# Kernel tuning notes

Measured on AMD Instinct MI355X. Metric: run time of the kernel, lower is better.

## Reference

```python
import jax, jax.numpy as jnp
from jax import lax
import numpy as np

D_MODEL = 4096
BATCH = 4
SEQ = 2048
DEPTH = 1
DEC_BATCH = 32
DEC_SEQ = 1
PAST_LEN = 8192

HEAD_DIM = 128
N_GROUPS_A = 3
HEADS_PER_GROUP = 8
N_HEADS_A = N_GROUPS_A * HEADS_PER_GROUP
WINDOWS = (128, 512, 2048)
DILATIONS = (1, 4, 16)
QBLOCK = 128
A_OUT = HEADS_PER_GROUP * HEAD_DIM
QKV_WIDTH = 3 * N_HEADS_A * HEAD_DIM
POOL_WINDOWS = (2, 4, 8, 16)
N_POOL_GROUPS = len(POOL_WINDOWS)
POOL_WIDTH = D_MODEL // 2
POOL_GROUP_WIDTH = POOL_WIDTH // N_POOL_GROUPS
POOL_OUT_GROUP = D_MODEL // N_POOL_GROUPS
POOL_HIST = max(POOL_WINDOWS) - 1
IN_WIDTH = QKV_WIDTH + POOL_WIDTH + 2 * D_MODEL
D_FF = -((-8 * D_MODEL) // (3 * 256)) * 256
RMS_EPS = 1e-6
ALIBI_MAX_EXP = 8.0


def rms_norm(x, g):
    xf = x.astype(jnp.float32)
    y = xf * lax.rsqrt(jnp.mean(xf * xf, axis=-1, keepdims=True) + RMS_EPS)
    return (y * g.astype(jnp.float32)).astype(x.dtype)


def alibi_slopes():
    s = np.array([2.0 ** (-ALIBI_MAX_EXP * (i + 1) / N_HEADS_A) for i in range(N_HEADS_A)], dtype=np.float32)
    return jnp.asarray(s.reshape(N_GROUPS_A, HEADS_PER_GROUP))


def project_inputs(h, w_in):
    b, t, _ = h.shape
    z = jnp.einsum('btd,de->bte', h, w_in)
    qkv = z[..., :QKV_WIDTH].reshape(b, t, 3, N_GROUPS_A, HEADS_PER_GROUP, HEAD_DIM)
    u = z[..., QKV_WIDTH:QKV_WIDTH + POOL_WIDTH]
    gates = z[..., QKV_WIDTH + POOL_WIDTH:].reshape(b, t, 2, D_MODEL)
    return qkv[:, :, 0], qkv[:, :, 1], qkv[:, :, 2], u, gates


def dilated_band_attention(q, k, v, dil, band, slopes):
    b, s_len, h, dh = q.shape
    n_sub = s_len // dil
    n_blk = -(-n_sub // QBLOCK)
    l_pad = n_blk * QBLOCK

    def to_sub(a):
        a = a.reshape(b, n_sub, dil, h, dh).transpose(0, 2, 1, 3, 4)
        return jnp.pad(a, ((0, 0), (0, 0), (0, l_pad - n_sub), (0, 0), (0, 0)))

    def windows(a):
        a = jnp.pad(a, ((0, 0), (0, 0), (QBLOCK, 0), (0, 0), (0, 0)))
        a = a.reshape(b, dil, n_blk + 1, QBLOCK, h, dh)
        return jnp.concatenate([a[:, :, :-1], a[:, :, 1:]], axis=3)

    qb = to_sub(q).reshape(b, dil, n_blk, QBLOCK, h, dh)
    kw = windows(to_sub(k))
    vw = windows(to_sub(v))
    scores = jnp.einsum('brnqhd,brnkhd->brnhqk', qb, kw,
                        preferred_element_type=jnp.float32) * (HEAD_DIM ** -0.5)
    q_idx = jnp.arange(QBLOCK)
    k_idx = jnp.arange(2 * QBLOCK) - QBLOCK
    delta = q_idx[:, None] - k_idx[None, :]
    k_sub = (jnp.arange(n_blk) * QBLOCK)[:, None, None] + k_idx[None, None, :]
    valid = (delta >= 0) & (delta <= band) & (k_sub >= 0)
    bias = -slopes[:, None, None] * (dil * delta).astype(jnp.float32)[None]
    scores = jnp.where(valid[None, None, :, None], scores + bias[None, None, None], -jnp.inf)
    m = jnp.max(scores, axis=-1)
    p = jnp.exp(scores - m[..., None])
    den = jnp.sum(p, axis=-1)
    num = jnp.einsum('brnhqk,brnkhd->brnqhd', p, vw.astype(jnp.float32))

    def from_sub(a):
        a = a.reshape((b, dil, l_pad) + a.shape[4:])[:, :, :n_sub]
        a = jnp.moveaxis(a, 1, 2)
        return a.reshape((b, s_len) + a.shape[3:])

    return from_sub(num), from_sub(jnp.swapaxes(m, 3, 4)), from_sub(jnp.swapaxes(den, 3, 4))


def dilated_cached_attention(q, k_new, v_new, k_buf, v_buf, dil, band, slopes):
    bd, t_new, h, dh = q.shape
    l_buf = k_buf.shape[1]
    kf = jnp.concatenate([k_buf, k_new.astype(k_buf.dtype)], axis=1)
    vf = jnp.concatenate([v_buf, v_new.astype(v_buf.dtype)], axis=1)
    steps = jnp.arange(band + 1)
    idx = l_buf + jnp.arange(t_new)[:, None] - dil * steps[None, :]
    valid = idx >= 0
    flat = jnp.clip(idx, 0).reshape(-1)
    kg = jnp.take(kf, flat, axis=1).reshape(bd, t_new, band + 1, h, dh)
    vg = jnp.take(vf, flat, axis=1).reshape(bd, t_new, band + 1, h, dh)
    scores = jnp.einsum('bthd,btkhd->bthk', q, kg,
                        preferred_element_type=jnp.float32) * (HEAD_DIM ** -0.5)
    scores = scores - (slopes[:, None] * (dil * steps).astype(jnp.float32)[None, :])[None, None]
    scores = jnp.where(valid[None, :, None, :], scores, -jnp.inf)
    m = jnp.max(scores, axis=-1)
    p = jnp.exp(scores - m[..., None])
    den = jnp.sum(p, axis=-1)
    num = jnp.einsum('bthk,btkhd->bthd', p, vg.astype(jnp.float32))
    return num, m, den, kf[:, t_new:], vf[:, t_new:]


def multi_scale_pool(u_hist, u_new, start_pos):
    b, t_new, _ = u_new.shape
    u = jnp.concatenate([u_hist.astype(jnp.float32), u_new.astype(jnp.float32)], axis=1)
    cs = jnp.concatenate([jnp.zeros((b, 1, POOL_WIDTH), jnp.float32), jnp.cumsum(u, axis=1)], axis=1)
    pos = start_pos + jnp.arange(t_new)
    un = u_new.astype(jnp.float32)
    outs = []
    for g, w in enumerate(POOL_WINDOWS):
        sl = slice(g * POOL_GROUP_WIDTH, (g + 1) * POOL_GROUP_WIDTH)
        tot = cs[:, POOL_HIST + 1:, sl] - cs[:, POOL_HIST + 1 - w:POOL_HIST + 1 - w + t_new, sl]
        cnt = jnp.minimum(w, pos + 1).astype(jnp.float32)
        outs.append(tot / cnt[None, :, None] - un[..., sl])
    return jnp.stack(outs, axis=2)


def finish_layer(x, attn_parts, pooled, gates, w_up_attn, w_pool_map, pool_scale, w_out,
                 norm_ffn, w_ffn_gate, w_ffn_up, w_ffn_down):
    b, t, _ = x.shape
    num = jnp.stack([p[0] for p in attn_parts])
    m = jnp.stack([p[1] for p in attn_parts])
    den = jnp.stack([p[2] for p in attn_parts])
    e = jnp.exp(m - jnp.max(m, axis=0, keepdims=True))
    attn = jnp.sum(e[..., None] * num, axis=0) / jnp.sum(e * den, axis=0)[..., None]
    a = jnp.einsum('bte,ed->btd', attn.reshape(b, t, A_OUT).astype(x.dtype), w_up_attn)
    pb = jnp.einsum('btgc,gce->btge', pooled.astype(x.dtype), w_pool_map).reshape(b, t, D_MODEL) * pool_scale
    mix = jax.nn.sigmoid(gates[:, :, 0]) * a + jax.nn.sigmoid(gates[:, :, 1]) * pb
    x = x + jnp.einsum('btd,de->bte', mix, w_out)
    hf = rms_norm(x, norm_ffn)
    ff = jax.nn.silu(jnp.einsum('btd,df->btf', hf, w_ffn_gate)) * jnp.einsum('btd,df->btf', hf, w_ffn_up)
    return x + jnp.einsum('btf,fd->btd', ff, w_ffn_down)


def setup_inputs(seed: int = 0) -> dict:
    key = jax.random.key(seed)
    ks = jax.random.split(key, 20)
    f32 = jnp.float32

    def nrm(k, shape, scale=1.0):
        return jax.random.normal(k, shape, f32) * scale

    def cache_shape(w):
        return (DEPTH, DEC_BATCH, min(w, PAST_LEN), HEADS_PER_GROUP, HEAD_DIM)

    return {
        'x_prompt': nrm(ks[0], (BATCH, SEQ, D_MODEL)),
        'x_sample': nrm(ks[1], (DEC_BATCH, DEC_SEQ, D_MODEL)),
        'cache_k_w128': nrm(ks[2], cache_shape(WINDOWS[0])),
        'cache_v_w128': nrm(ks[3], cache_shape(WINDOWS[0])),
        'cache_k_w512': nrm(ks[4], cache_shape(WINDOWS[1])),
        'cache_v_w512': nrm(ks[5], cache_shape(WINDOWS[1])),
        'cache_k_w2048': nrm(ks[6], cache_shape(WINDOWS[2])),
        'cache_v_w2048': nrm(ks[7], cache_shape(WINDOWS[2])),
        'state_pool': nrm(ks[8], (DEPTH, DEC_BATCH, POOL_HIST, POOL_WIDTH)),
        'norm_mix': 1.0 + nrm(ks[9], (DEPTH, D_MODEL), 0.02),
        'w_in': nrm(ks[10], (DEPTH, D_MODEL, IN_WIDTH), D_MODEL ** -0.5),
        'w_up_attn': nrm(ks[11], (DEPTH, A_OUT, D_MODEL), A_OUT ** -0.5),
        'w_pool_map': nrm(ks[12], (DEPTH, N_POOL_GROUPS, POOL_GROUP_WIDTH, POOL_OUT_GROUP), POOL_GROUP_WIDTH ** -0.5),
        'pool_scale': 1.0 + nrm(ks[13], (DEPTH, D_MODEL), 0.02),
        'w_out': nrm(ks[14], (DEPTH, D_MODEL, D_MODEL), D_MODEL ** -0.5),
        'norm_ffn': 1.0 + nrm(ks[15], (DEPTH, D_MODEL), 0.02),
        'w_ffn_gate': nrm(ks[16], (DEPTH, D_MODEL, D_FF), D_MODEL ** -0.5),
        'w_ffn_up': nrm(ks[17], (DEPTH, D_MODEL, D_FF), D_MODEL ** -0.5),
        'w_ffn_down': nrm(ks[18], (DEPTH, D_FF, D_MODEL), D_FF ** -0.5),
        'norm_final': 1.0 + nrm(ks[19], (D_MODEL,), 0.02),
    }


def reference(x_prompt, x_sample, cache_k_w128, cache_v_w128, cache_k_w512, cache_v_w512,
              cache_k_w2048, cache_v_w2048, state_pool, norm_mix, w_in, w_up_attn, w_pool_map,
              pool_scale, w_out, norm_ffn, w_ffn_gate, w_ffn_up, w_ffn_down, norm_final):
    slopes = alibi_slopes()
    k_caches = (cache_k_w128, cache_k_w512, cache_k_w2048)
    v_caches = (cache_v_w128, cache_v_w512, cache_v_w2048)
    xp, xs = x_prompt, x_sample
    n_prompt, seq_len = x_prompt.shape[0], x_prompt.shape[1]
    kp_out = [[] for _ in WINDOWS]
    vp_out = [[] for _ in WINDOWS]
    ksm_out = [[] for _ in WINDOWS]
    vsm_out = [[] for _ in WINDOWS]
    pool_p_out, pool_s_out = [], []
    for l in range(DEPTH):
        hp = rms_norm(xp, norm_mix[l])
        hs = rms_norm(xs, norm_mix[l])
        qp, kp, vp, up, gp = project_inputs(hp, w_in[l])
        qs, ksm, vsm, us, gs = project_inputs(hs, w_in[l])
        parts_p, parts_s = [], []
        for g in range(N_GROUPS_A):
            dil = DILATIONS[g]
            band = WINDOWS[g] // dil
            parts_p.append(dilated_band_attention(qp[:, :, g], kp[:, :, g], vp[:, :, g], dil, band, slopes[g]))
            num, m, den, kb, vb = dilated_cached_attention(
                qs[:, :, g], ksm[:, :, g], vsm[:, :, g], k_caches[g][l], v_caches[g][l], dil, band, slopes[g])
            parts_s.append((num, m, den))
            rows = min(WINDOWS[g], seq_len)
            kp_out[g].append(kp[:, seq_len - rows:, g])
            vp_out[g].append(vp[:, seq_len - rows:, g])
            ksm_out[g].append(kb)
            vsm_out[g].append(vb)
        pooled_p = multi_scale_pool(jnp.zeros((n_prompt, POOL_HIST, POOL_WIDTH), up.dtype), up, 0)
        pooled_s = multi_scale_pool(state_pool[l], us, PAST_LEN)
        pool_p_out.append(up[:, seq_len - POOL_HIST:])
        pool_s_out.append(jnp.concatenate([state_pool[l], us.astype(state_pool.dtype)], axis=1)[:, -POOL_HIST:])
        xp = finish_layer(xp, parts_p, pooled_p, gp, w_up_attn[l], w_pool_map[l], pool_scale[l], w_out[l],
                          norm_ffn[l], w_ffn_gate[l], w_ffn_up[l], w_ffn_down[l])
        xs = finish_layer(xs, parts_s, pooled_s, gs, w_up_attn[l], w_pool_map[l], pool_scale[l], w_out[l],
                          norm_ffn[l], w_ffn_gate[l], w_ffn_up[l], w_ffn_down[l])
    y_prompt = rms_norm(xp, norm_final)
    y_sample = rms_norm(xs, norm_final)
    return (y_prompt, y_sample,
            jnp.stack(kp_out[0]), jnp.stack(vp_out[0]), jnp.stack(kp_out[1]), jnp.stack(vp_out[1]),
            jnp.stack(kp_out[2]), jnp.stack(vp_out[2]), jnp.stack(pool_p_out),
            jnp.stack(ksm_out[0]), jnp.stack(vsm_out[0]), jnp.stack(ksm_out[1]), jnp.stack(vsm_out[1]),
            jnp.stack(ksm_out[2]), jnp.stack(vsm_out[2]), jnp.stack(pool_s_out))
```

## Files before the change

### kernel.hip

```cpp
#include <hip/hip_runtime.h>
#include <cstdio>
#include <cstdint>
#include <cmath>
namespace pg8 {
#define PG8_LAS __attribute__((address_space(3)))
typedef unsigned short bf16_t;
typedef short bf16x8 __attribute__((ext_vector_type(8)));
typedef float f32x4 __attribute__((ext_vector_type(4)));
typedef unsigned u32x4 __attribute__((ext_vector_type(4)));
constexpr int BM = 256, BK = 64, HALF = 128, HTB = HALF * BK * 2  , STAGE_BYTES = 8 * HTB, NXCD = 8, WGM = 8;

__host__ __device__ __forceinline__ int lds_byte(int r, int c) { const int st = (r >> 4) * 2 + (c >> 5), rr = r & 15, cc = c & 31, ob = rr * 64 + cc * 2; return st * 1024 + (ob ^ (((ob >> 9) & 1) << 5)); }
__host__ __device__ __forceinline__ void stage_rc(int b, int& R, int& C) { const int st = b / 1024, sb = b % 1024, swz = sb ^ (((sb >> 9) & 1) << 5); R = (st >> 1) * 16 + swz / 64; C = (st & 1) * 32 + (swz % 64) / 2; }
__host__ __device__ __forceinline__ int perm32(int rho) { const int n = rho >> 4, i = rho & 15; return 8 * (i >> 2) + 4 * n + (i & 3); }

struct Unit { int pm, pn; };
struct Gemm { const bf16_t* A; const bf16_t* Bt; int K, lda, ashift; size_t astride; };

struct StaticOrder {
    int nM, nN, nwg, G, c;
    __host__ __device__ void init(int M, int N, int G_, int c_) { nM = M / BM; nN = N / BM; nwg = nM * nN; G = G_; c = c_; }
    __host__ __device__ bool next(int i, Unit& u) const {
        const long L = (long)i * G + c; if (L >= nwg) return false;
        int wgid = (int)L; { const int q = nwg / NXCD, r = nwg % NXCD, xcd = wgid % NXCD, off = wgid / NXCD; wgid = (xcd < r ? xcd * (q + 1) : r * (q + 1) + (xcd - r) * q) + off; }
        const int nig = WGM * nN, gid = wgid / nig, fm = gid * WGM, gsz = (nM - fm) < WGM ? (nM - fm) : WGM;
        u.pm = fm + ((wgid % nig) % gsz); u.pn = (wgid % nig) / gsz; return true;
    }
    __device__ __forceinline__ void a_ready(const Unit&) const {}
    __device__ __forceinline__ void done(const Unit&) const {}
};

typedef float f32x2_cv __attribute__((ext_vector_type(2))); typedef __bf16 bf16x2_cv __attribute__((ext_vector_type(2)));
__device__ __forceinline__ unsigned cvt_pk_bf16(float lo, float hi) { const f32x2_cv v = {lo, hi}; const bf16x2_cv b = __builtin_convertvector(v, bf16x2_cv); return __builtin_bit_cast(unsigned, b); }
typedef float f32x2 __attribute__((ext_vector_type(2)));

struct NoBg { __device__ __forceinline__ void step() {} __device__ __forceinline__ void flush() {} };
template <class Epi, class Sched, bool ALIGN_EPI = false, bool SP2 = false, class Bg = NoBg>
__device__ __forceinline__ void gemm_phase(PG8_LAS unsigned char* lds, const Gemm g, const Sched& S, const Epi& E, Bg& bg) {
    const int tid = threadIdx.x, wid = __builtin_amdgcn_readfirstlane(tid >> 6), lane = tid & 63, wr = wid >> 2, wc = wid & 3, fr = lane & 15, fq = lane >> 4;
    const int K = g.K, nt = K / BK, lda = g.lda;
    unsigned voffA[2], voffB[2];
#pragma unroll
    for (int i = 0; i < 2; ++i) { int R, C; stage_rc(tid * 16 + i * 8192, R, C); const int Rb = Epi::PERM ? ((R & ~31) + perm32(R & 31)) : R;
        voffA[i] = (unsigned)(R * lda + C) * 2u; voffB[i] = (unsigned)(Rb * K + C) * 2u; }
    const size_t kstep = (size_t)(BK * 2);
    const size_t hsB = (size_t)HALF * K * 2, hsA = (size_t)HALF * lda * 2;
    const size_t tsB = 2 * hsB, tsA = 2 * hsA;
    const unsigned ldsw = (unsigned)wid * 1024u;
    const int aoff = lds_byte(wr * 64 + fr, fq * 8), boff = lds_byte(wc * 32 + fr, fq * 8);
#define PG8_SA(b, h) (((b) * 2 + (h)) * HTB)
#define PG8_SB(b, h) ((4 + (b) * 2 + (h)) * HTB)
#define PG8_STAGE(bufoff, gbase, voff) do { _Pragma("unroll") for (int _i = 0; _i < 2; ++_i) \
        __builtin_amdgcn_global_load_lds((const unsigned*)((const char*)(gbase) + (voff)[_i]), (PG8_LAS unsigned*)(lds + (bufoff) + ldsw + _i * 8192), 16, 0, 0); } while (0)
#define PG8_LDA(dst, b, h) do { _Pragma("unroll") for (int m = 0; m < 4; ++m) _Pragma("unroll") for (int k = 0; k < 2; ++k) dst[m][k] = *(const PG8_LAS bf16x8*)(lds + PG8_SA(b, h) + aoff + m * 2048 + k * 1024); } while (0)
#define PG8_LDB(dst, b, h) do { _Pragma("unroll") for (int n = 0; n < 2; ++n) _Pragma("unroll") for (int k = 0; k < 2; ++k) dst[n][k] = *(const PG8_LAS bf16x8*)(lds + PG8_SB(b, h) + boff + n * 2048 + k * 1024); } while (0)
#define PG8_MMA(ai, bj, At, Bt) do { __builtin_amdgcn_s_setprio(1); _Pragma("unroll") for (int m = 0; m < 4; ++m) _Pragma("unroll") for (int n = 0; n < 2; ++n) _Pragma("unroll") for (int k = 0; k < 2; ++k) \
        acc[ai][bj][m][n] = __builtin_amdgcn_mfma_f32_16x16x32_bf16(Bt[n][k], At[m][k], acc[ai][bj][m][n], 0, 0, 0); __builtin_amdgcn_s_setprio(0); } while (0)
#define PG8_WAIT_V(n) asm volatile("s_waitcnt vmcnt(" #n ")" ::: "memory")
#define PG8_WAIT_L(n) asm volatile("s_waitcnt lgkmcnt(" #n ")" ::: "memory")
#define PG8_BAR __builtin_amdgcn_s_barrier()
#define PG8_SCHED __builtin_amdgcn_sched_barrier(0)
    Unit cur, nxt; int ui = 0;
// ... 2 lines not shown
#pragma unroll
    for (int a = 0; a < 2; ++a)
#pragma unroll
        for (int b = 0; b < 2; ++b)
#pragma unroll
            for (int m = 0; m < 4; ++m)
#pragma unroll
                for (int n = 0; n < 2; ++n) acc[a][b][m][n] = (f32x4){0.f, 0.f, 0.f, 0.f};
    bf16x8 At[4][2], B0[2][2], B1[2][2];
    const char* cA = (const char*)g.A + (size_t)cur.pm * tsA + (size_t)(cur.pn >> g.ashift) * g.astride; const char* cB = (const char*)g.Bt + (size_t)cur.pn * tsB;
    S.a_ready(cur);
    if constexpr (SP2) {
        PG8_STAGE(PG8_SB(0, 0), cB, voffB); PG8_STAGE(PG8_SB(0, 1), cB + hsB, voffB); PG8_STAGE(PG8_SA(0, 0), cA, voffA); PG8_STAGE(PG8_SA(0, 1), cA + hsA, voffA);
        if (wr == 1) PG8_BAR;
        PG8_WAIT_V(2); PG8_BAR;
        PG8_STAGE(PG8_SB(1, 0), cB + kstep, voffB); PG8_STAGE(PG8_SA(1, 0), cA + kstep, voffA); PG8_STAGE(PG8_SB(1, 1), cB + hsB + kstep, voffB);
        PG8_WAIT_V(6); PG8_BAR;
    } else {
        PG8_STAGE(PG8_SB(0, 0), cB, voffB); PG8_STAGE(PG8_SA(0, 0), cA, voffA); PG8_STAGE(PG8_SB(0, 1), cB + hsB, voffB); PG8_STAGE(PG8_SA(0, 1), cA + hsA, voffA);
        if (wr == 1) PG8_BAR;
        PG8_WAIT_V(4); PG8_BAR;
        PG8_STAGE(PG8_SB(1, 0), cB + kstep, voffB); PG8_STAGE(PG8_SA(1, 0), cA + kstep, voffA); PG8_STAGE(PG8_SB(1, 1), cB + hsB + kstep, voffB);
        PG8_WAIT_V(6); PG8_BAR;
    }
    for (;;) {
        const bool has_next = S.next(ui + 1, nxt);
        const char* nA = has_next ? (const char*)g.A + (size_t)nxt.pm * tsA + (size_t)(nxt.pn >> g.ashift) * g.astride : cA; const char* nB = has_next ? (const char*)g.Bt + (size_t)nxt.pn * tsB : cB;
        for (int t = 0; t < nt; t += 2) {
            const bool last = (t == nt - 2);
            const char* a1 = cA + (size_t)(t + 1) * kstep;
            const char* a2 = last ? nA : cA + (size_t)(t + 2) * kstep; const char* b2 = last ? nB : cB + (size_t)(t + 2) * kstep;
            const char* a3 = a2 + kstep; const char* b3 = b2 + kstep;
            if (last && has_next) S.a_ready(nxt);
            bg.step();
            if constexpr (SP2) {
            PG8_LDB(B0, 0, 0); PG8_LDB(B1, 0, 1); PG8_SCHED; PG8_LDA(At, 0, 0); PG8_STAGE(PG8_SA(1, 1), a1 + hsA, voffA);
            PG8_WAIT_V(8); PG8_WAIT_L(0); PG8_BAR; PG8_MMA(0, 0, At, B0); PG8_MMA(0, 1, At, B1); PG8_BAR; PG8_SCHED;
            PG8_LDA(At, 0, 1); PG8_STAGE(PG8_SB(0, 0), b2, voffB); PG8_STAGE(PG8_SB(0, 1), b2 + hsB, voffB); PG8_STAGE(PG8_SA(0, 0), a2, voffA);
            PG8_WAIT_V(8); PG8_WAIT_L(0); PG8_BAR; PG8_MMA(1, 0, At, B0); PG8_MMA(1, 1, At, B1); PG8_BAR; PG8_SCHED;
            PG8_LDB(B0, 1, 0); PG8_LDB(B1, 1, 1); PG8_SCHED; PG8_LDA(At, 1, 0); PG8_STAGE(PG8_SA(0, 1), a2 + hsA, voffA);
            PG8_WAIT_V(8); PG8_WAIT_L(0); PG8_BAR; PG8_MMA(0, 0, At, B0); PG8_MMA(0, 1, At, B1); PG8_BAR; PG8_SCHED;
            PG8_LDA(At, 1, 1); PG8_STAGE(PG8_SB(1, 0), b3, voffB); PG8_STAGE(PG8_SB(1, 1), b3 + hsB, voffB); PG8_STAGE(PG8_SA(1, 0), a3, voffA);
            PG8_WAIT_V(8); PG8_WAIT_L(0); PG8_BAR; PG8_MMA(1, 0, At, B0); PG8_MMA(1, 1, At, B1); PG8_BAR; PG8_SCHED;
            } else {
            PG8_LDB(B0, 0, 0); PG8_SCHED; PG8_LDA(At, 0, 0); PG8_STAGE(PG8_SA(1, 1), a1 + hsA, voffA);
            PG8_WAIT_L(8); PG8_BAR; PG8_WAIT_L(0); PG8_MMA(0, 0, At, B0); PG8_BAR; PG8_SCHED;
            PG8_LDB(B1, 0, 1); PG8_STAGE(PG8_SB(0, 0), b2, voffB);
// ... 402 lines not shown
    const float *p_XP, *p_XS, *p_CK0, *p_CV0, *p_CK1, *p_CV1, *p_CK2, *p_CV2, *p_SP, *p_NMIX, *p_WIN, *p_WUP, *p_WPOOL, *p_PSCALE, *p_WOUT, *p_NFFN, *p_WG, *p_WU, *p_WD, *p_NFIN;
    float* out; unsigned char* ws;
};
enum { I_XP = 0, I_XS, I_CK0, I_CV0, I_CK1, I_CV1, I_CK2, I_CV2, I_SP, I_NMIX, I_WIN, I_WUP, I_WPOOL, I_PSCALE, I_WOUT, I_NFFN, I_WG, I_WU, I_WD, I_NFIN };

__device__ __forceinline__ float wave_sum(float v) {
#pragma unroll
    for (int o = 1; o < 64; o <<= 1) v += __shfl_xor(v, o);
    return v;
}
__device__ __forceinline__ float wave_max(float v) {
#pragma unroll
    for (int o = 1; o < 64; o <<= 1) v = fmaxf(v, __shfl_xor(v, o));
    return v;
}
__device__ __forceinline__ void p0_transpose_item(const float* W, int K, int N, bf16* WT, int k0, int n0, int out_row0, const float* kscale, LAS float* scr, int lane) {
    float wv[32];
#pragma unroll
    for (int i = 0; i < 32; ++i) wv[i] = W[(size_t)(k0 + 2 * i + (lane >> 5)) * N + n0 + (lane & 31)];
    if (kscale) {
#pragma unroll
        for (int i = 0; i < 32; ++i) wv[i] *= kscale[k0 + 2 * i + (lane >> 5)]; }
#pragma unroll
    for (int i = 0; i < 32; ++i) scr[(2 * i + (lane >> 5)) * 33 + (lane & 31)] = wv[i];
    LDS_WAIT(); asm volatile("" ::: "memory");
    const int c = lane & 7;
#pragma unroll
    for (int j = 0; j < 4; ++j) { const int n = (lane >> 3) + 8 * j; const LAS float* s = scr + (8 * c) * 33 + n;
        v4u o; o.x = pk2(s[0 * 33], s[1 * 33]); o.y = pk2(s[2 * 33], s[3 * 33]); o.z = pk2(s[4 * 33], s[5 * 33]); o.w = pk2(s[6 * 33], s[7 * 33]);
        *(GAS v4u*)(WT + (size_t)(out_row0 + n) * K + k0 + 8 * c) = o; }
    LDS_WAIT(); asm volatile("" ::: "memory");
}
__device__ __forceinline__ void rms_row_to_bf16(const float* xrow, const float* gain, bf16* orow, int lane) {
    const GAS f32x4* xr = (const GAS f32x4*)xrow + lane; const GAS f32x4* gr = (const GAS f32x4*)gain + lane;
    f32x4 v[16]; float s = 0.f;
#pragma unroll
    for (int j = 0; j < 16; ++j) { v[j] = xr[64 * j]; s += (v[j].x * v[j].x + v[j].y * v[j].y) + (v[j].z * v[j].z + v[j].w * v[j].w); }
    const float rstd = 1.0f / sqrtf(wave_sum(s) * (1.0f / D) + RMS_EPS);
    GAS v2u* o8 = (GAS v2u*)orow + lane;
#pragma unroll
    for (int j = 0; j < 16; ++j) { const f32x4 g = gr[64 * j]; v2u w; w.x = pk2(v[j].x * rstd * g.x, v[j].y * rstd * g.y); w.y = pk2(v[j].z * rstd * g.z, v[j].w * rstd * g.w); o8[64 * j] = w; }
}
__device__ __forceinline__ void p0_cache_copy(const float* src, float* dst, int W, int gt, int NT) {
    const int per = (W - 1) * 256; const int total = NSMP * per;
    const GAS f32x4* s4 = (const GAS f32x4*)src; GAS f32x4* d4 = (GAS f32x4*)dst;
// ... 1 lines not shown
        f32x4 v[4]; int di[4];
#pragma unroll
        for (int k = 0; k < 4; ++k) { const int i = i0 + k * NT; const int n = i / per, rem = i - n * per; di[k] = n * W * 256 + rem; if (i < total) v[k] = s4[(size_t)di[k] + 256]; }
#pragma unroll
        for (int k = 0; k < 4; ++k) { const int i = i0 + k * NT; if (i < total) d4[(size_t)di[k]] = v[k]; }
    }
}
__device__ __forceinline__ void p0_prologue(Frame& F) {
    LAS float* scr = (LAS float*)(F.lds + RING_OFF + F.wave * 16384);
    const int gw = F.vcu * NWAVES + F.wave, NGW = F.G * NWAVES;
    bf16* WIN = (bf16*)(F.ws + WS_WIN); bf16* WUP = (bf16*)(F.ws + WS_WUP); bf16* WPL = (bf16*)(F.ws + WS_WPL); bf16* WOUT = (bf16*)(F.ws + WS_WOUT); bf16* WGU = (bf16*)(F.ws + WS_WGU); bf16* WDN = (bf16*)(F.ws + WS_WDN);
    constexpr int IT_IN = (D / 64) * (INW / 32), IT_UP = (GW / 64) * (D / 32), IT_PL1 = (512 / 64) * (GW / 32), IT_PL = 4 * IT_PL1, IT_OUT = (D / 64) * (D / 32), IT_G = (D / 64) * (FF / 32), IT_DN = (FF / 64) * (D / 32);
    constexpr int NITEMS = IT_IN + IT_UP + IT_PL + IT_OUT + IT_DN;
    for (int it = gw; it < NITEMS; it += NGW) {
        int r = it;
        if (r < IT_IN) { const int nb = r % (INW / 32), kb = r / (INW / 32); p0_transpose_item(F.p_WIN, D, INW, WIN, 64 * kb, 32 * nb, 32 * nb, nullptr, scr, F.lane); continue; } r -= IT_IN;
        if (r < IT_UP) { const int nb = r % (D / 32), kb = r / (D / 32); p0_transpose_item(F.p_WUP, GW, D, WUP, 64 * kb, 32 * nb, 32 * nb, nullptr, scr, F.lane); continue; } r -= IT_UP;
        if (r < IT_PL) { const int g = r / IT_PL1, q = r % IT_PL1, nb = q % (GW / 32), kb = q / (GW / 32);
            p0_transpose_item(F.p_WPOOL + (size_t)g * 512 * GW, 512, GW, WPL, 64 * kb, 32 * nb, g * GW + 32 * nb, nullptr, scr, F.lane); continue; } r -= IT_PL;
        if (r < IT_OUT) { const int nb = r % (D / 32), kb = r / (D / 32); p0_transpose_item(F.p_WOUT, D, D, WOUT, 64 * kb, 32 * nb, 32 * nb, nullptr, scr, F.lane); continue; } r -= IT_OUT;
        { const int nb = r % (D / 32), kb = r / (D / 32); p0_transpose_item(F.p_WD, FF, D, WDN, 64 * kb, 32 * nb, 32 * nb, nullptr, scr, F.lane); }
    }
    bf16* HN = (bf16*)(F.ws + WS_HN);
    for (int m = gw; m < MP; m += NGW) {
        if (m < MPR) rms_row_to_bf16(F.p_XP + (size_t)m * D, F.p_NMIX, HN + (size_t)m * D, F.lane);
        else if (m < MREAL) rms_row_to_bf16(F.p_XS + (size_t)(m - MPR) * D, F.p_NMIX, HN + (size_t)m * D, F.lane);
        else { GAS v4u* o = (GAS v4u*)(HN + (size_t)m * D) + F.lane;
#pragma unroll
            for (int j = 0; j < 8; ++j) o[64 * j] = (v4u){0u, 0u, 0u, 0u}; }
    }
    const int gt = F.vcu * (NWAVES * 64) + F.tid, NT = F.G * NWAVES * 64;
    { float* rs = (float*)(F.ws + WS_CTL) + CW_RSS; for (int i = gt; i < MP; i += NT) rs[i] = 0.f; }
    { const GAS f32x4* s4 = (const GAS f32x4*)F.p_SP; GAS f32x4* d4 = (GAS f32x4*)(F.out + O_PS); constexpr int per = (PHIST - 1) * (PW / 4), tot = NSMP * per;
      for (int i = gt; i < tot; i += NT) { const int n = i / per, rem = i - n * per; d4[(size_t)n * PHIST * (PW / 4) + rem] = s4[(size_t)n * PHIST * (PW / 4) + (PW / 4) + rem]; } }
}

__device__ __forceinline__ void p2_convert_wgu(Frame& F, LAS float* scr, int gwave, int ngw) {
    bf16* WGU = (bf16*)(F.ws + WS_WGU); constexpr int IT_G = (D / 64) * (FF / 32);
    for (int r = gwave; r < 2 * IT_G; r += ngw) { const int up = r >= IT_G ? 1 : 0, q = r - up * IT_G, nb = q % (FF / 32), kb = q / (FF / 32), n0 = 32 * nb;
        if (up) p0_transpose_item(F.p_WU, D, FF, WGU, 64 * kb, n0, (n0 >> 7) * 256 + (n0 & 127) + 128, F.p_NFFN, scr, F.lane);
        else    p0_transpose_item(F.p_WG, D, FF, WGU, 64 * kb, n0, (n0 >> 7) * 256 + (n0 & 127), F.p_NFFN, scr, F.lane); }
}
__device__ __forceinline__ float alibi_slope_log2e(int g, int h) { return exp2f(-8.0f * (float)(g * 8 + h + 1) / 24.0f) * 1.4426950408889634f; }
__device__ __forceinline__ float dot8(v4u a, v4u b) {
    return (bflo(a.x) * bflo(b.x) + bfhi(a.x) * bfhi(b.x)) + (bflo(a.y) * bflo(b.y) + bfhi(a.y) * bfhi(b.y)) + (bflo(a.z) * bflo(b.z) + bfhi(a.z) * bfhi(b.z)) + (bflo(a.w) * bflo(b.w) + bfhi(a.w) * bfhi(b.w));
}
__device__ __forceinline__ void attn_naive_prompt(const bf16* QB, const bf16* KB, const bf16* VB, bf16* ATT, int m, int j, LAS float* pl, int lane) {
    const int t = m & (SEQ - 1);
    float Mx = -INFINITY, den = 0.f, a0 = 0.f, a1 = 0.f;
#pragma unroll 1
    for (int g = 0; g < 3; ++g) {
        const int d = g == 0 ? 1 : (g == 1 ? 4 : 16); const int tq = t / d; const int nk = (tq < 128 ? tq : 128) + 1;
        const float sl = alibi_slope_log2e(g, j) * (float)d;
        const size_t hoff = (size_t)g * GW + j * HD;
        const GAS v4u* qp = (const GAS v4u*)(QB + (size_t)m * QKVW + hoff);
        float s[3];
// ... 205 lines not shown
            *(GAS v2u*)(pb + (size_t)t * PW) = o; }
    }
}
__device__ __forceinline__ void pool_naive(const Frame& F, const float* UB, bf16* PL, int gt, int NT) {
    constexpr int C4 = PW / 4, NCH = SEQ / 32;
    for (int i = gt; i < NB * NCH * C4; i += NT) {
        const int c4 = i % C4, rc = (i / C4) % NCH, b = i / (C4 * NCH), c = 4 * c4; const int grp = __builtin_amdgcn_readfirstlane(c >> 9);
        if (grp == 0) pool_chunk<2>(UB, PL, b, 32 * rc, c); else if (grp == 1) pool_chunk<4>(UB, PL, b, 32 * rc, c); else if (grp == 2) pool_chunk<8>(UB, PL, b, 32 * rc, c); else pool_chunk<16>(UB, PL, b, 32 * rc, c);
    }
    for (int i = gt; i < NSMP * C4; i += NT) {
        const int n = i / C4, c = 4 * (i - n * C4); const int grp = __builtin_amdgcn_readfirstlane(c >> 9);
        if (grp == 0) pool_task<2>(UB, F.p_SP, PL, MPR + n, c); else if (grp == 1) pool_task<4>(UB, F.p_SP, PL, MPR + n, c); else if (grp == 2) pool_task<8>(UB, F.p_SP, PL, MPR + n, c); else pool_task<16>(UB, F.p_SP, PL, MPR + n, c);
    }
}
constexpr int SK_RED_PITCH = 33;
template <int NACC>
__device__ __forceinline__ void skinny_partial(const bf16* A, int lda, const bf16* B0, const bf16* B1, int ldb, int K, LAS float* red, int wave, int lane) {
    const int r32 = lane & 31, hh = lane >> 5, ks = K >> 3, nst = ks >> 4;
    const bf16* ap = A + (size_t)r32 * lda + wave * ks + 8 * hh;
    const bf16* bp0 = B0 + (size_t)r32 * ldb + wave * ks + 8 * hh;
    const bf16* bp1 = B1 + (size_t)r32 * ldb + wave * ks + 8 * hh;
    f32x16 acc0, acc1;
#pragma unroll
    for (int i = 0; i < 16; ++i) { acc0[i] = 0.f; acc1[i] = 0.f; }
#pragma unroll 16
    for (int s_ = 0; s_ < nst; ++s_) {
        const bf16x8_t af = *(const GAS bf16x8_t*)(ap + 16 * s_);
        const bf16x8_t bf0 = *(const GAS bf16x8_t*)(bp0 + 16 * s_);
        acc0 = __builtin_amdgcn_mfma_f32_32x32x16_bf16(af, bf0, acc0, 0, 0, 0);
        if (NACC == 2) { const bf16x8_t bf1 = *(const GAS bf16x8_t*)(bp1 + 16 * s_); acc1 = __builtin_amdgcn_mfma_f32_32x32x16_bf16(af, bf1, acc1, 0, 0, 0); }
    }
    LAS float* rw = red + wave * (NACC * 32 * SK_RED_PITCH);
#pragma unroll
    for (int i = 0; i < 16; ++i) { rw[crow16(i, hh) * SK_RED_PITCH + r32] = acc0[i]; if (NACC == 2) rw[(32 + crow16(i, hh)) * SK_RED_PITCH + r32] = acc1[i]; }
}
template <int NACC>
__device__ __forceinline__ void skinny_reduce(LAS const float* red, int tid, float (&v)[NACC][2]) {
    const int row = tid >> 4, c = (tid & 15) * 2;
#pragma unroll
    for (int a = 0; a < NACC; ++a) { float s0 = 0.f, s1 = 0.f;
#pragma unroll
        for (int w = 0; w < NWAVES; ++w) { const LAS float* p = red + w * (NACC * 32 * SK_RED_PITCH) + (a * 32 + row) * SK_RED_PITCH + c; s0 += p[0]; s1 += p[1]; }
        v[a][0] = s0; v[a][1] = s1; }
}
__device__ __forceinline__ void skinny_share(int nmain, int G, int c, int& idx, int& share) { const int first = nmain % G; if (first == 0) { idx = c; share = G; } else { idx = c - first; share = G - first; } }
// ... 96 lines not shown
    bf16* NUMB = (bf16*)(F.ws + WS_FFB); float* MLB = (float*)(F.ws + WS_FFB + 64 * MiB);
    const int gw = F.vcu * NWAVES + F.wave, NGW = F.G * NWAVES;
    pg8::NoBg nobg;
    BgStream bgs; bgs.init(F.p_CK0, F.p_CV0, F.p_CK1, F.p_CV1, F.p_CK2, F.p_CV2, F.out, F.ws + WS_DUMP + (size_t)(F.vcu * NWAVES + F.wave) * 1024, F.vcu * NWAVES + F.wave); bgs.begin(lane_now());
    LAS float* SKRED = (LAS float*)(F.lds + RING_OFF);

    if (IN(0)) { p0_prologue(F); if (BOTH(0)) GRID_BAR(); }

    if (IN(1)) {
        pg8::Gemm g{HN, WIN, D, D, 30, 0}; pg8::StaticOrder S; S.init(MPR, INW, F.G, (int)blockIdx.x);
        static_assert(WS_KB - WS_QB == WS_VB - WS_KB, "q/k/v buffers equally spaced");
        pg8::EpiIn E{QB, (WS_KB - WS_QB) / 2, GB, UB, F.out, 0.08838834764831845f * 1.4426950408889634f};
        pg8::gemm_phase<pg8::EpiIn, pg8::StaticOrder, true, true>(F.lds + RING_OFF, g, S, E, nobg);
        { int idx, share; skinny_share((MPR / 256) * (INW / 256), F.G, (int)blockIdx.x, idx, share);
          if (idx >= 0) for (int t = idx; t < INW / 32; t += share) {
              skinny_partial<1>(HN + (size_t)MPR * D, D, WIN + (size_t)32 * t * D, WIN, D, D, SKRED, F.wave, F.lane); LDS_WAIT(); __syncthreads();
              float v[1][2]; skinny_reduce<1>(SKRED, F.tid, v);
              sk_emit_in(QB, (WS_KB - WS_QB) / 2, GB, UB, F.out, 0.08838834764831845f * 1.4426950408889634f, F.tid >> 4, 32 * t + 2 * (F.tid & 15), v[0][0], v[0][1]); __syncthreads(); } }
        if (BOTH(1)) GRID_BAR();
    }

    if (IN(2)) {
        LAS unsigned char* wb = F.lds + RING_OFF + F.wave * 16384;
        LAS float* pl = (LAS float*)(wb + 9216);
        _Pragma("unroll 1") for (int ph = 0; ph < 2; ++ph) {
            if ((ph == 0) == (F.wave < 4)) p2_convert_wgu(F, (LAS float*)wb, gw, NGW);
            else { for (int it = gw; it < NB * 3 * NH * 64; it += NGW) attn_mfma_tile(QB, KB, VB, NUMB, MLB, it, wb, F.lane); }
        }
        if (F.wave < 3) { const int t = F.vcu * 3 + F.wave;
            if (t < NSMP * NH * 3) { const int gq = t % 3, nj = t / 3, n = nj >> 3, j = nj & 7;
                if (gq == 0) attn_sample_partial<0>(F.p_CK0, F.p_CV0, F.out, QB, NUMB, MLB, n, j, pl, F.lane);
                else if (gq == 1) attn_sample_partial<1>(F.p_CK1, F.p_CV1, F.out, QB, NUMB, MLB, n, j, pl, F.lane);
                else attn_sample_partial<2>(F.p_CK2, F.p_CV2, F.out, QB, NUMB, MLB, n, j, pl, F.lane); } }
        pool_naive(F, UB, PL, F.vcu * (NWAVES * 64) + F.tid, F.G * NWAVES * 64);
        if (BOTH(2)) GRID_BAR();
    }

    if (IN(3)) {
        attn_combine(NUMB, MLB, ATT, F.vcu * (NWAVES * 64) + F.tid, F.G * NWAVES * 64);
        pg8::Gemm g{PL, WPL, 512, PW, 2, 512 * 2}; pg8::StaticOrder S; S.init(MPR, D, F.G, (int)blockIdx.x);
        pg8::EpiPool E{GB, F.p_PSCALE, TB};
        pg8::gemm_phase<pg8::EpiPool, pg8::StaticOrder, true, true>(F.lds + RING_OFF, g, S, E, nobg);
        { int idx, share; skinny_share((MPR / 256) * (D / 256), F.G, (int)blockIdx.x, idx, share);
          if (idx >= 0) for (int t = idx; t < D / 32; t += share) {
              skinny_partial<1>(PL + (size_t)MPR * PW + (t >> 5) * 512, PW, WPL + (size_t)32 * t * 512, WPL, 512, 512, SKRED, F.wave, F.lane); LDS_WAIT(); __syncthreads();
              float v[1][2]; skinny_reduce<1>(SKRED, F.tid, v);
              sk_emit_pool(GB, F.p_PSCALE, TB, F.tid >> 4, 32 * t + 2 * (F.tid & 15), v[0][0], v[0][1]); __syncthreads(); } }
        if (BOTH(3)) GRID_BAR();
    }
    if (IN(4)) {
        pg8::Gemm g{ATT, WUP, GW, GW, 30, 0}; pg8::StaticOrder S; S.init(MPR, D, F.G, (int)blockIdx.x);
        pg8::EpiUp E{GB, TB, MIX};
        pg8::gemm_phase<pg8::EpiUp, pg8::StaticOrder, true, true>(F.lds + RING_OFF, g, S, E, nobg);
        { int idx, share; skinny_share((MPR / 256) * (D / 256), F.G, (int)blockIdx.x, idx, share);
          if (idx >= 0) for (int t = idx; t < D / 32; t += share) {
              skinny_partial<1>(ATT + (size_t)MPR * GW, GW, WUP + (size_t)32 * t * GW, WUP, GW, GW, SKRED, F.wave, F.lane); LDS_WAIT(); __syncthreads();
              float v[1][2]; skinny_reduce<1>(SKRED, F.tid, v);
              sk_emit_up(GB, TB, MIX, F.tid >> 4, 32 * t + 2 * (F.tid & 15), v[0][0], v[0][1]); __syncthreads(); } }
        if (BOTH(4)) GRID_BAR();
    }

    if (IN(5)) {
        pg8::Gemm g{MIX, WOUT, D, D, 30, 0}; pg8::StaticOrder S; S.init(MPR, D, F.G, (int)blockIdx.x);
        pg8::EpiOut E{F.p_XP, F.p_XS, F.out + O_Y, X1B, rowss};
        pg8::gemm_phase<pg8::EpiOut, pg8::StaticOrder, true, true>(F.lds + RING_OFF, g, S, E, nobg);
        { int idx, share; skinny_share((MPR / 256) * (D / 256), F.G, (int)blockIdx.x, idx, share);
          if (idx >= 0) for (int t = idx; t < D / 32; t += share) {
              skinny_partial<1>(MIX + (size_t)MPR * D, D, WOUT + (size_t)32 * t * D, WOUT, D, D, SKRED, F.wave, F.lane); LDS_WAIT(); __syncthreads();
              float v[1][2]; skinny_reduce<1>(SKRED, F.tid, v);
              sk_emit_out(F.p_XS, F.out + O_Y, X1B, rowss, F.tid >> 4, 32 * t + 2 * (F.tid & 15), v[0][0], v[0][1], F.tid); __syncthreads(); } }
        if (BOTH(5)) GRID_BAR();
    }

    if (IN(6)) {
        pg8::Gemm g{X1B, WGU, D, D, 30, 0}; pg8::StaticOrder S; S.init(MPR, 2 * FF, F.G, (int)blockIdx.x);
        pg8::EpiFF E{rowss, FFB};
        bgs.begin(lane_now());
        pg8::gemm_phase<pg8::EpiFF, pg8::StaticOrder, true, true, BgStream>(F.lds + RING_OFF, g, S, E, bgs);
        { int idx, share; skinny_share((MPR / 256) * (2 * FF / 256), F.G, (int)blockIdx.x, idx, share);
          if (idx >= 0) for (int t = idx; t < FF / 32; t += share) { const int f0 = 32 * t; const bf16* b0 = WGU + (size_t)((f0 >> 7) * 256 + (f0 & 127)) * D;
              skinny_partial<2>(X1B + (size_t)MPR * D, D, b0, b0 + (size_t)128 * D, D, D, SKRED, F.wave, F.lane); LDS_WAIT(); __syncthreads();
              float v[2][2]; skinny_reduce<2>(SKRED, F.tid, v);
              sk_emit_ff(rowss, FFB, F.tid >> 4, f0 + 2 * (F.tid & 15), v[0][0], v[0][1], v[1][0], v[1][1]); __syncthreads(); } }
        if (BOTH(6)) GRID_BAR();
    }

    if (IN(7)) {
        pg8::Gemm g{FFB, WDN, FF, FF, 30, 0}; pg8::StaticOrder S; S.init(MPR, D, F.G, (int)blockIdx.x);
        pg8::EpiDown E{F.out + O_Y};
        bgs.begin(lane_now());
        pg8::gemm_phase<pg8::EpiDown, pg8::StaticOrder, true, true, BgStream>(F.lds + RING_OFF, g, S, E, bgs);
        { int idx, share; skinny_share((MPR / 256) * (D / 256), F.G, (int)blockIdx.x, idx, share);
          if (idx >= 0) for (int t = idx; t < D / 32; t += share) {
              skinny_partial<1>(FFB + (size_t)MPR * FF, FF, WDN + (size_t)32 * t * FF, WDN, FF, FF, SKRED, F.wave, F.lane); LDS_WAIT(); __syncthreads();
              float v[1][2]; skinny_reduce<1>(SKRED, F.tid, v);
              sk_emit_down(F.out + O_Y, F.tid >> 4, 32 * t + 2 * (F.tid & 15), v[0][0], v[0][1]); __syncthreads(); } }
        if (BOTH(7)) GRID_BAR();
    }

    if (IN(8)) {
        bgs.begin(lane_now());
        while (bgs.left) { asm volatile("s_waitcnt vmcnt(0)" ::: "memory"); bgs.step(); }
        bgs.flush();
        { const int ln = lane_now(); for (int m = gw; m < MREAL; m += NGW) final_norm_row(F.out + O_Y + (size_t)m * D, F.p_NFIN, ln); }
    }
#undef IN
#undef BOTH
#undef GRID_BAR
}
// ... 24 lines not shown
```

Baseline: 4.068 ms.

## Store transposed weights in LDS-tile-blocked layout for contiguous B staging

The weight transpose prologue now writes B matrices in a blocked layout that matches the swizzled LDS stage image, with the row permutation folded in. The GEMM B loads then use contiguous per-thread offsets and a per-k-tile stride instead of strided rows. The skinny decode GEMV path is rewritten to index the same blocked layout. This is meant to make global-to-LDS B loads fully contiguous, at the cost of more complex address arithmetic in the skinny path and in the transpose writes.

```diff
diff --git a/kernel.hip b/kernel.hip
--- a/kernel.hip
+++ b/kernel.hip
@@ -13,6 +13,11 @@
 __host__ __device__ __forceinline__ int lds_byte(int r, int c) { const int st = (r >> 4) * 2 + (c >> 5), rr = r & 15, cc = c & 31, ob = rr * 64 + cc * 2; return st * 1024 + (ob ^ (((ob >> 9) & 1) << 5)); }
 __host__ __device__ __forceinline__ void stage_rc(int b, int& R, int& C) { const int st = b / 1024, sb = b % 1024, swz = sb ^ (((sb >> 9) & 1) << 5); R = (st >> 1) * 16 + swz / 64; C = (st & 1) * 32 + (swz % 64) / 2; }
 __host__ __device__ __forceinline__ int perm32(int rho) { const int n = rho >> 4, i = rho & 15; return 8 * (i >> 2) + 4 * n + (i & 3); }
+template <bool PERM> __host__ __device__ __forceinline__ size_t bl_off(int row, int k, int nt) {
+    const int r128 = row & 127, w = r128 & 31;
+    const int R = PERM ? ((r128 & 96) + ((w >> 2) & 1) * 16 + (w >> 3) * 4 + (w & 3)) : r128;
+    return (((size_t)(row >> 8) * nt + (k >> 6)) * 2 + ((row >> 7) & 1)) * 16384 + (size_t)lds_byte(R, k & 63);
+}
 
 struct Unit { int pm, pn; };
 struct Gemm { const bf16_t* A; const bf16_t* Bt; int K, lda, ashift; size_t astride; };
@@ -42,10 +47,11 @@
     unsigned voffA[2], voffB[2];
 #pragma unroll
     for (int i = 0; i < 2; ++i) { int R, C; stage_rc(tid * 16 + i * 8192, R, C); const int Rb = Epi::PERM ? ((R & ~31) + perm32(R & 31)) : R;
-        voffA[i] = (unsigned)(R * lda + C) * 2u; voffB[i] = (unsigned)(Rb * K + C) * 2u; }
+        voffA[i] = (unsigned)(R * lda + C) * 2u; voffB[i] = (unsigned)(tid * 16 + i * 8192); (void)Rb; }
     const size_t kstep = (size_t)(BK * 2);
-    const size_t hsB = (size_t)HALF * K * 2, hsA = (size_t)HALF * lda * 2;
-    const size_t tsB = 2 * hsB, tsA = 2 * hsA;
+    const size_t kstepB = (size_t)(2 * HTB);
+    const size_t hsB = (size_t)HTB, hsA = (size_t)HALF * lda * 2;
+    const size_t tsB = (size_t)nt * kstepB, tsA = 2 * hsA;
     const unsigned ldsw = (unsigned)wid * 1024u;
     const int aoff = lds_byte(wr * 64 + fr, fq * 8), boff = lds_byte(wc * 32 + fr, fq * 8);
 #define PG8_SA(b, h) (((b) * 2 + (h)) * HTB)
@@ -78,13 +84,13 @@
         PG8_STAGE(PG8_SB(0, 0), cB, voffB); PG8_STAGE(PG8_SB(0, 1), cB + hsB, voffB); PG8_STAGE(PG8_SA(0, 0), cA, voffA); PG8_STAGE(PG8_SA(0, 1), cA + hsA, voffA);
         if (wr == 1) PG8_BAR;
         PG8_WAIT_V(2); PG8_BAR;
-        PG8_STAGE(PG8_SB(1, 0), cB + kstep, voffB); PG8_STAGE(PG8_SA(1, 0), cA + kstep, voffA); PG8_STAGE(PG8_SB(1, 1), cB + hsB + kstep, voffB);
+        PG8_STAGE(PG8_SB(1, 0), cB + kstepB, voffB); PG8_STAGE(PG8_SA(1, 0), cA + kstep, voffA); PG8_STAGE(PG8_SB(1, 1), cB + hsB + kstepB, voffB);
         PG8_WAIT_V(6); PG8_BAR;
     } else {
         PG8_STAGE(PG8_SB(0, 0), cB, voffB); PG8_STAGE(PG8_SA(0, 0), cA, voffA); PG8_STAGE(PG8_SB(0, 1), cB + hsB, voffB); PG8_STAGE(PG8_SA(0, 1), cA + hsA, voffA);
         if (wr == 1) PG8_BAR;
         PG8_WAIT_V(4); PG8_BAR;
-        PG8_STAGE(PG8_SB(1, 0), cB + kstep, voffB); PG8_STAGE(PG8_SA(1, 0), cA + kstep, voffA); PG8_STAGE(PG8_SB(1, 1), cB + hsB + kstep, voffB);
+        PG8_STAGE(PG8_SB(1, 0), cB + kstepB, voffB); PG8_STAGE(PG8_SA(1, 0), cA + kstep, voffA); PG8_STAGE(PG8_SB(1, 1), cB + hsB + kstepB, voffB);
         PG8_WAIT_V(6); PG8_BAR;
     }
     for (;;) {
@@ -93,8 +99,8 @@
         for (int t = 0; t < nt; t += 2) {
             const bool last = (t == nt - 2);
             const char* a1 = cA + (size_t)(t + 1) * kstep;
-            const char* a2 = last ? nA : cA + (size_t)(t + 2) * kstep; const char* b2 = last ? nB : cB + (size_t)(t + 2) * kstep;
-            const char* a3 = a2 + kstep; const char* b3 = b2 + kstep;
+            const char* a2 = last ? nA : cA + (size_t)(t + 2) * kstep; const char* b2 = last ? nB : cB + (size_t)(t + 2) * kstepB;
+            const char* a3 = a2 + kstep; const char* b3 = b2 + kstepB;
             if (last && has_next) S.a_ready(nxt);
             bg.step();
             if constexpr (SP2) {
@@ -527,6 +533,7 @@
     for (int o = 1; o < 64; o <<= 1) v = fmaxf(v, __shfl_xor(v, o));
     return v;
 }
+template <bool PERM>
 __device__ __forceinline__ void p0_transpose_item(const float* W, int K, int N, bf16* WT, int k0, int n0, int out_row0, const float* kscale, LAS float* scr, int lane) {
     float wv[32];
 #pragma unroll
@@ -541,7 +548,7 @@
 #pragma unroll
     for (int j = 0; j < 4; ++j) { const int n = (lane >> 3) + 8 * j; const LAS float* s = scr + (8 * c) * 33 + n;
         v4u o; o.x = pk2(s[0 * 33], s[1 * 33]); o.y = pk2(s[2 * 33], s[3 * 33]); o.z = pk2(s[4 * 33], s[5 * 33]); o.w = pk2(s[6 * 33], s[7 * 33]);
-        *(GAS v4u*)(WT + (size_t)(out_row0 + n) * K + k0 + 8 * c) = o; }
+        *(GAS v4u*)((GAS char*)WT + pg8::bl_off<PERM>(out_row0 + n, k0 + 8 * c, K >> 6)) = o; }
     LDS_WAIT(); asm volatile("" ::: "memory");
 }
 __device__ __forceinline__ void rms_row_to_bf16(const float* xrow, const float* gain, bf16* orow, int lane) {
@@ -573,12 +580,12 @@
     constexpr int NITEMS = IT_IN + IT_UP + IT_PL + IT_OUT + IT_DN;
     for (int it = gw; it < NITEMS; it += NGW) {
         int r = it;
-        if (r < IT_IN) { const int nb = r % (INW / 32), kb = r / (INW / 32); p0_transpose_item(F.p_WIN, D, INW, WIN, 64 * kb, 32 * nb, 32 * nb, nullptr, scr, F.lane); continue; } r -= IT_IN;
-        if (r < IT_UP) { const int nb = r % (D / 32), kb = r / (D / 32); p0_transpose_item(F.p_WUP, GW, D, WUP, 64 * kb, 32 * nb, 32 * nb, nullptr, scr, F.lane); continue; } r -= IT_UP;
+        if (r < IT_IN) { const int nb = r % (INW / 32), kb = r / (INW / 32); p0_transpose_item<true>(F.p_WIN, D, INW, WIN, 64 * kb, 32 * nb, 32 * nb, nullptr, scr, F.lane); continue; } r -= IT_IN;
+        if (r < IT_UP) { const int nb = r % (D / 32), kb = r / (D / 32); p0_transpose_item<true>(F.p_WUP, GW, D, WUP, 64 * kb, 32 * nb, 32 * nb, nullptr, scr, F.lane); continue; } r -= IT_UP;
         if (r < IT_PL) { const int g = r / IT_PL1, q = r % IT_PL1, nb = q % (GW / 32), kb = q / (GW / 32);
-            p0_transpose_item(F.p_WPOOL + (size_t)g * 512 * GW, 512, GW, WPL, 64 * kb, 32 * nb, g * GW + 32 * nb, nullptr, scr, F.lane); continue; } r -= IT_PL;
-        if (r < IT_OUT) { const int nb = r % (D / 32), kb = r / (D / 32); p0_transpose_item(F.p_WOUT, D, D, WOUT, 64 * kb, 32 * nb, 32 * nb, nullptr, scr, F.lane); continue; } r -= IT_OUT;
-        { const int nb = r % (D / 32), kb = r / (D / 32); p0_transpose_item(F.p_WD, FF, D, WDN, 64 * kb, 32 * nb, 32 * nb, nullptr, scr, F.lane); }
+            p0_transpose_item<true>(F.p_WPOOL + (size_t)g * 512 * GW, 512, GW, WPL, 64 * kb, 32 * nb, g * GW + 32 * nb, nullptr, scr, F.lane); continue; } r -= IT_PL;
+        if (r < IT_OUT) { const int nb = r % (D / 32), kb = r / (D / 32); p0_transpose_item<false>(F.p_WOUT, D, D, WOUT, 64 * kb, 32 * nb, 32 * nb, nullptr, scr, F.lane); continue; } r -= IT_OUT;
+        { const int nb = r % (D / 32), kb = r / (D / 32); p0_transpose_item<false>(F.p_WD, FF, D, WDN, 64 * kb, 32 * nb, 32 * nb, nullptr, scr, F.lane); }
     }
     bf16* HN = (bf16*)(F.ws + WS_HN);
     for (int m = gw; m < MP; m += NGW) {
@@ -597,8 +604,8 @@
 __device__ __forceinline__ void p2_convert_wgu(Frame& F, LAS float* scr, int gwave, int ngw) {
     bf16* WGU = (bf16*)(F.ws + WS_WGU); constexpr int IT_G = (D / 64) * (FF / 32);
     for (int r = gwave; r < 2 * IT_G; r += ngw) { const int up = r >= IT_G ? 1 : 0, q = r - up * IT_G, nb = q % (FF / 32), kb = q / (FF / 32), n0 = 32 * nb;
-        if (up) p0_transpose_item(F.p_WU, D, FF, WGU, 64 * kb, n0, (n0 >> 7) * 256 + (n0 & 127) + 128, F.p_NFFN, scr, F.lane);
-        else    p0_transpose_item(F.p_WG, D, FF, WGU, 64 * kb, n0, (n0 >> 7) * 256 + (n0 & 127), F.p_NFFN, scr, F.lane); }
+        if (up) p0_transpose_item<true>(F.p_WU, D, FF, WGU, 64 * kb, n0, (n0 >> 7) * 256 + (n0 & 127) + 128, F.p_NFFN, scr, F.lane);
+        else    p0_transpose_item<true>(F.p_WG, D, FF, WGU, 64 * kb, n0, (n0 >> 7) * 256 + (n0 & 127), F.p_NFFN, scr, F.lane); }
 }
 __device__ __forceinline__ float alibi_slope_log2e(int g, int h) { return exp2f(-8.0f * (float)(g * 8 + h + 1) / 24.0f) * 1.4426950408889634f; }
 __device__ __forceinline__ float dot8(v4u a, v4u b) {
@@ -834,21 +841,23 @@
     }
 }
 constexpr int SK_RED_PITCH = 33;
-template <int NACC>
-__device__ __forceinline__ void skinny_partial(const bf16* A, int lda, const bf16* B0, const bf16* B1, int ldb, int K, LAS float* red, int wave, int lane) {
-    const int r32 = lane & 31, hh = lane >> 5, ks = K >> 3, nst = ks >> 4;
+template <int NACC, bool PERM>
+__device__ __forceinline__ void skinny_partial(const bf16* A, int lda, const bf16* B, int brow0, int K, LAS float* red, int wave, int lane) {
+    const int r32 = lane & 31, hh = lane >> 5, ks = K >> 3, nst = ks >> 4, nt = K >> 6; const unsigned ku0 = (unsigned)(__builtin_amdgcn_readfirstlane(wave) * ks);
     const bf16* ap = A + (size_t)r32 * lda + wave * ks + 8 * hh;
-    const bf16* bp0 = B0 + (size_t)r32 * ldb + wave * ks + 8 * hh;
-    const bf16* bp1 = B1 + (size_t)r32 * ldb + wave * ks + 8 * hh;
+    const GAS char* bb = (const GAS char*)B;
+    const unsigned rb0 = (unsigned)pg8::bl_off<PERM>(brow0 + r32, 0, nt), x5 = rb0 & 32u, rbase = (rb0 ^ x5) + 16u * (unsigned)hh;
+    const unsigned loE = rbase + (x5 ^ ((ku0 & 16u) << 1)), loO = loE ^ 32u;
     f32x16 acc0, acc1;
 #pragma unroll
     for (int i = 0; i < 16; ++i) { acc0[i] = 0.f; acc1[i] = 0.f; }
 #pragma unroll 16
     for (int s_ = 0; s_ < nst; ++s_) {
         const bf16x8_t af = *(const GAS bf16x8_t*)(ap + 16 * s_);
-        const bf16x8_t bf0 = *(const GAS bf16x8_t*)(bp0 + 16 * s_);
+        const unsigned ku = ku0 + 16u * (unsigned)s_; const GAS char* sb = bb + (size_t)((ku >> 6) * 32768u + ((ku >> 5) & 1u) * 1024u); const unsigned bo = (s_ & 1) ? loO : loE;
+        const bf16x8_t bf0 = *(const GAS bf16x8_t*)(sb + bo);
         acc0 = __builtin_amdgcn_mfma_f32_32x32x16_bf16(af, bf0, acc0, 0, 0, 0);
-        if (NACC == 2) { const bf16x8_t bf1 = *(const GAS bf16x8_t*)(bp1 + 16 * s_); acc1 = __builtin_amdgcn_mfma_f32_32x32x16_bf16(af, bf1, acc1, 0, 0, 0); }
+        if (NACC == 2) { const bf16x8_t bf1 = *(const GAS bf16x8_t*)(sb + bo + 16384); acc1 = __builtin_amdgcn_mfma_f32_32x32x16_bf16(af, bf1, acc1, 0, 0, 0); }
     }
     LAS float* rw = red + wave * (NACC * 32 * SK_RED_PITCH);
 #pragma unroll
@@ -975,7 +984,7 @@
         pg8::gemm_phase<pg8::EpiIn, pg8::StaticOrder, true, true>(F.lds + RING_OFF, g, S, E, nobg);
         { int idx, share; skinny_share((MPR / 256) * (INW / 256), F.G, (int)blockIdx.x, idx, share);
           if (idx >= 0) for (int t = idx; t < INW / 32; t += share) {
-              skinny_partial<1>(HN + (size_t)MPR * D, D, WIN + (size_t)32 * t * D, WIN, D, D, SKRED, F.wave, F.lane); LDS_WAIT(); __syncthreads();
+              skinny_partial<1, true>(HN + (size_t)MPR * D, D, WIN, 32 * t, D, SKRED, F.wave, F.lane); LDS_WAIT(); __syncthreads();
               float v[1][2]; skinny_reduce<1>(SKRED, F.tid, v);
               sk_emit_in(QB, (WS_KB - WS_QB) / 2, GB, UB, F.out, 0.08838834764831845f * 1.4426950408889634f, F.tid >> 4, 32 * t + 2 * (F.tid & 15), v[0][0], v[0][1]); __syncthreads(); } }
         if (BOTH(1)) GRID_BAR();
@@ -1004,7 +1013,7 @@
         pg8::gemm_phase<pg8::EpiPool, pg8::StaticOrder, true, true>(F.lds + RING_OFF, g, S, E, nobg);
         { int idx, share; skinny_share((MPR / 256) * (D / 256), F.G, (int)blockIdx.x, idx, share);
           if (idx >= 0) for (int t = idx; t < D / 32; t += share) {
-              skinny_partial<1>(PL + (size_t)MPR * PW + (t >> 5) * 512, PW, WPL + (size_t)32 * t * 512, WPL, 512, 512, SKRED, F.wave, F.lane); LDS_WAIT(); __syncthreads();
+              skinny_partial<1, true>(PL + (size_t)MPR * PW + (t >> 5) * 512, PW, WPL, 32 * t, 512, SKRED, F.wave, F.lane); LDS_WAIT(); __syncthreads();
               float v[1][2]; skinny_reduce<1>(SKRED, F.tid, v);
               sk_emit_pool(GB, F.p_PSCALE, TB, F.tid >> 4, 32 * t + 2 * (F.tid & 15), v[0][0], v[0][1]); __syncthreads(); } }
         if (BOTH(3)) GRID_BAR();
@@ -1015,7 +1024,7 @@
         pg8::gemm_phase<pg8::EpiUp, pg8::StaticOrder, true, true>(F.lds + RING_OFF, g, S, E, nobg);
         { int idx, share; skinny_share((MPR / 256) * (D / 256), F.G, (int)blockIdx.x, idx, share);
           if (idx >= 0) for (int t = idx; t < D / 32; t += share) {
-              skinny_partial<1>(ATT + (size_t)MPR * GW, GW, WUP + (size_t)32 * t * GW, WUP, GW, GW, SKRED, F.wave, F.lane); LDS_WAIT(); __syncthreads();
+              skinny_partial<1, true>(ATT + (size_t)MPR * GW, GW, WUP, 32 * t, GW, SKRED, F.wave, F.lane); LDS_WAIT(); __syncthreads();
               float v[1][2]; skinny_reduce<1>(SKRED, F.tid, v);
               sk_emit_up(GB, TB, MIX, F.tid >> 4, 32 * t + 2 * (F.tid & 15), v[0][0], v[0][1]); __syncthreads(); } }
         if (BOTH(4)) GRID_BAR();
@@ -1027,7 +1036,7 @@
         pg8::gemm_phase<pg8::EpiOut, pg8::StaticOrder, true, true>(F.lds + RING_OFF, g, S, E, nobg);
         { int idx, share; skinny_share((MPR / 256) * (D / 256), F.G, (int)blockIdx.x, idx, share);
           if (idx >= 0) for (int t = idx; t < D / 32; t += share) {
-              skinny_partial<1>(MIX + (size_t)MPR * D, D, WOUT + (size_t)32 * t * D, WOUT, D, D, SKRED, F.wave, F.lane); LDS_WAIT(); __syncthreads();
+              skinny_partial<1, false>(MIX + (size_t)MPR * D, D, WOUT, 32 * t, D, SKRED, F.wave, F.lane); LDS_WAIT(); __syncthreads();
               float v[1][2]; skinny_reduce<1>(SKRED, F.tid, v);
               sk_emit_out(F.p_XS, F.out + O_Y, X1B, rowss, F.tid >> 4, 32 * t + 2 * (F.tid & 15), v[0][0], v[0][1], F.tid); __syncthreads(); } }
         if (BOTH(5)) GRID_BAR();
@@ -1039,8 +1048,8 @@
         bgs.begin(lane_now());
         pg8::gemm_phase<pg8::EpiFF, pg8::StaticOrder, true, true, BgStream>(F.lds + RING_OFF, g, S, E, bgs);
         { int idx, share; skinny_share((MPR / 256) * (2 * FF / 256), F.G, (int)blockIdx.x, idx, share);
-          if (idx >= 0) for (int t = idx; t < FF / 32; t += share) { const int f0 = 32 * t; const bf16* b0 = WGU + (size_t)((f0 >> 7) * 256 + (f0 & 127)) * D;
-              skinny_partial<2>(X1B + (size_t)MPR * D, D, b0, b0 + (size_t)128 * D, D, D, SKRED, F.wave, F.lane); LDS_WAIT(); __syncthreads();
+          if (idx >= 0) for (int t = idx; t < FF / 32; t += share) { const int f0 = 32 * t;
+              skinny_partial<2, true>(X1B + (size_t)MPR * D, D, WGU, (f0 >> 7) * 256 + (f0 & 127), D, SKRED, F.wave, F.lane); LDS_WAIT(); __syncthreads();
               float v[2][2]; skinny_reduce<2>(SKRED, F.tid, v);
               sk_emit_ff(rowss, FFB, F.tid >> 4, f0 + 2 * (F.tid & 15), v[0][0], v[0][1], v[1][0], v[1][1]); __syncthreads(); } }
         if (BOTH(6)) GRID_BAR();
@@ -1053,7 +1062,7 @@
         pg8::gemm_phase<pg8::EpiDown, pg8::StaticOrder, true, true, BgStream>(F.lds + RING_OFF, g, S, E, bgs);
         { int idx, share; skinny_share((MPR / 256) * (D / 256), F.G, (int)blockIdx.x, idx, share);
           if (idx >= 0) for (int t = idx; t < D / 32; t += share) {
-              skinny_partial<1>(FFB + (size_t)MPR * FF, FF, WDN + (size_t)32 * t * FF, WDN, FF, FF, SKRED, F.wave, F.lane); LDS_WAIT(); __syncthreads();
+              skinny_partial<1, false>(FFB + (size_t)MPR * FF, FF, WDN, 32 * t, FF, SKRED, F.wave, F.lane); LDS_WAIT(); __syncthreads();
               float v[1][2]; skinny_reduce<1>(SKRED, F.tid, v);
               sk_emit_down(F.out + O_Y, F.tid >> 4, 32 * t + 2 * (F.tid & 15), v[0][0], v[0][1]); __syncthreads(); } }
         if (BOTH(7)) GRID_BAR();
```

Measured after the change: 3.873 ms. -4.8%, faster.
